# Optimization experiments

Measured on AMD Instinct MI355X. Metric: run time of the kernel, lower is better.

The kernel has to match this reference:

```python
"""Hybrid bidirectional encoder block (Hymba-style parallel head groups).

Each layer: sandwich RMSNorm around (a) a token-mixing sub-layer whose single combined
input projection is partitioned into a Hyena order-2 group (bidirectional implicit long
convolution via FFT between short-conv gates) and a differential-attention group (rotary
q/k, two softmax maps per head, learned lambda), concatenated into one output projection;
and (b) a dense squared-ReLU MLP.

Inputs: x (BATCH, SEQ, D_MODEL) float32 plus per-layer parameters stacked on a leading DEPTH axis.
Output: (BATCH, SEQ, D_MODEL).
"""
import math
import jax
import jax.numpy as jnp
from jax import lax

D_MODEL = 1024
BATCH = 8
SEQ = 4096
DEPTH = 1

HYENA_WIDTH = D_MODEL // 2
ATTN_WIDTH = D_MODEL - HYENA_WIDTH
ATTN_HEAD_DIM = 64
ATTN_HEADS = ATTN_WIDTH // (2 * ATTN_HEAD_DIM)
IN_WIDTH = 3 * HYENA_WIDTH + 3 * ATTN_WIDTH
FILTER_EMB_DIM = 33
FILTER_ORDER = 64
FILTER_TARGET = 1e-2
FILTER_FAST_DECAY_PCT = 0.3
FILTER_SLOW_DECAY_PCT = 1.5
D_FF = 4 * D_MODEL
ROPE_THETA = 10000.0
Q_BLOCK = 128
NORM_EPS = 1e-6
SUBLN_EPS = 1e-5


F32 = jnp.float32


def rms_norm(x, gain, eps=NORM_EPS):
    xf = x.astype(F32)
    y = xf * lax.rsqrt(jnp.mean(xf * xf, axis=-1, keepdims=True) + eps)
    return (y * gain.astype(F32)).astype(x.dtype)


def short_conv_centred(u, w, b):
    L = u.shape[1]
    up = jnp.pad(u, ((0, 0), (1, 1), (0, 0)))
    return up[:, 0:L] * w[0] + up[:, 1:L + 1] * w[1] + up[:, 2:L + 2] * w[2] + b


def hyena_positional_features(L):
    bands = (FILTER_EMB_DIM - 1) // 2
    t = jnp.linspace(0.0, 1.0, L, dtype=F32)[:, None]
    w = (2.0 * math.pi / L) * jnp.arange(L, dtype=F32)[:, None]
    f = jnp.linspace(1e-4, bands - 1, bands, dtype=F32)[None, :]
    fw = f * w
    return jnp.concatenate([t, jnp.cos(fw), -jnp.sin(fw)], axis=-1)


def hyena_decay_window(L):
    t = jnp.linspace(0.0, 1.0, L, dtype=F32)[:, None]
    max_decay = math.log(FILTER_TARGET) / FILTER_FAST_DECAY_PCT
    min_decay = math.log(FILTER_TARGET) / FILTER_SLOW_DECAY_PCT
    deltas = jnp.linspace(min_decay, max_decay, HYENA_WIDTH, dtype=F32)[None, :]
    return jnp.exp(-t * jnp.abs(deltas))


def implicit_filters(z, decay, w1, b1, w2, b2, w3, b3, w4, freq):
    freq = freq.astype(F32)
    h = jnp.sin(freq * (z @ w1.astype(F32) + b1.astype(F32)))
    h = jnp.sin(freq * (h @ w2.astype(F32) + b2.astype(F32)))
    h = jnp.sin(freq * (h @ w3.astype(F32) + b3.astype(F32)))
    h = (h @ w4.astype(F32)).reshape(z.shape[0], 2, HYENA_WIDTH)
    h = h * decay[:, None, :]
    return h[:, 0], h[:, 1]


def fft_conv(u, h):
    L = u.shape[1]
    n = 2 * L
    uf = jnp.fft.rfft(u, n=n, axis=1)
    hf = jnp.fft.rfft(h, n=n, axis=0)
    return jnp.fft.irfft(uf * hf[None], n=n, axis=1)[:, :L]


def bidirectional_long_conv(u, h_fwd, h_bwd, bias):
    u32 = u.astype(F32)
    y_fwd = fft_conv(u32, h_fwd)
    y_bwd = jnp.flip(fft_conv(jnp.flip(u32, axis=1), h_bwd), axis=1)
    return y_fwd + y_bwd + u32 * bias.astype(F32)


def hyena_mixer(u, conv_w, conv_b, h_fwd, h_bwd, filt_bias):
    u = short_conv_centred(u, conv_w, conv_b)
    x0, x1, v = jnp.split(u, 3, axis=-1)
    y = bidirectional_long_conv(v * x1, h_fwd, h_bwd, filt_bias)
    return (y * x0.astype(F32)).astype(u.dtype)


def rope_tables(L):
    inv = ROPE_THETA ** (-jnp.arange(0, ATTN_HEAD_DIM, 2, dtype=F32) / ATTN_HEAD_DIM)
    ang = jnp.arange(L, dtype=F32)[:, None] * inv[None, :]
    ang = jnp.concatenate([ang, ang], axis=-1)
    return jnp.cos(ang), jnp.sin(ang)


def apply_rope(x, cos, sin):
    x = x.astype(F32)
    x1, x2 = jnp.split(x, 2, axis=-1)
    rot = jnp.concatenate([-x2, x1], axis=-1)
    return x * cos[None, :, None, None, :] + rot * sin[None, :, None, None, :]


def differential_attention(q, k, v, lam):
    B, S = q.shape[0], q.shape[1]
    nb = S // Q_BLOCK
    qb = q.reshape(B, nb, Q_BLOCK, ATTN_HEADS, 2, ATTN_HEAD_DIM).transpose(1, 0, 3, 4, 2, 5)
    kt = k.transpose(0, 2, 3, 1, 4)
    vt = v.astype(F32).transpose(0, 2, 1, 3)

    def block(q_blk):
        s = jnp.einsum('bhcqd,bhcsd->bhcqs', q_blk, kt)
        p = jax.nn.softmax(s, axis=-1)
        w = p[:, :, 0] - lam * p[:, :, 1]
        return jnp.einsum('bhqs,bhse->bhqe', w, vt)

    o = lax.map(block, qb)
    return o.transpose(1, 0, 3, 2, 4).reshape(B, S, ATTN_HEADS, 2 * ATTN_HEAD_DIM)


def setup_inputs(seed: int = 0) -> dict:
    key = jax.random.key(seed)
    ks = jax.random.split(key, 32)

    def nrm(k, shape, std):
        return std * jax.random.normal(k, shape, F32)

    def gain(k, n):
        return 1.0 + nrm(k, (DEPTH, n), 0.01)

    return {
        'x': jax.random.normal(ks[0], (BATCH, SEQ, D_MODEL), F32),
        'attn_pre_gain': gain(ks[1], D_MODEL),
        'attn_post_gain': gain(ks[2], D_MODEL),
        'w_in': nrm(ks[3], (DEPTH, D_MODEL, IN_WIDTH), D_MODEL ** -0.5),
        'conv_w': nrm(ks[4], (DEPTH, 3, 3 * HYENA_WIDTH), 3 ** -0.5),
        'conv_b': nrm(ks[5], (DEPTH, 3 * HYENA_WIDTH), 0.02),
        'filt_w1': nrm(ks[6], (DEPTH, FILTER_EMB_DIM, FILTER_ORDER), FILTER_EMB_DIM ** -0.5),
        'filt_b1': nrm(ks[7], (DEPTH, FILTER_ORDER), 0.1),
        'filt_w2': nrm(ks[8], (DEPTH, FILTER_ORDER, FILTER_ORDER), FILTER_ORDER ** -0.5),
        'filt_b2': nrm(ks[9], (DEPTH, FILTER_ORDER), 0.1),
        'filt_w3': nrm(ks[10], (DEPTH, FILTER_ORDER, FILTER_ORDER), FILTER_ORDER ** -0.5),
        'filt_b3': nrm(ks[11], (DEPTH, FILTER_ORDER), 0.1),
        'filt_w4': nrm(ks[12], (DEPTH, FILTER_ORDER, 2 * HYENA_WIDTH), 0.02),
        'filt_freq': 1.0 + nrm(ks[13], (DEPTH, FILTER_ORDER), 0.01),
        'filt_bias': nrm(ks[14], (DEPTH, HYENA_WIDTH), 1.0),
        'lam_q1': nrm(ks[15], (DEPTH, ATTN_HEAD_DIM), 0.1),
        'lam_k1': nrm(ks[16], (DEPTH, ATTN_HEAD_DIM), 0.1),
        'lam_q2': nrm(ks[17], (DEPTH, ATTN_HEAD_DIM), 0.1),
        'lam_k2': nrm(ks[18], (DEPTH, ATTN_HEAD_DIM), 0.1),
        'subln_gain': gain(ks[19], 2 * ATTN_HEAD_DIM),
        'w_out': nrm(ks[20], (DEPTH, HYENA_WIDTH + ATTN_WIDTH, D_MODEL), (HYENA_WIDTH + ATTN_WIDTH) ** -0.5),
        'mlp_pre_gain': gain(ks[21], D_MODEL),
        'mlp_post_gain': gain(ks[22], D_MODEL),
        'w_up': nrm(ks[23], (DEPTH, D_MODEL, D_FF), D_MODEL ** -0.5),
        'w_down': nrm(ks[24], (DEPTH, D_FF, D_MODEL), D_FF ** -0.5),
    }


def reference(x, attn_pre_gain, attn_post_gain, w_in, conv_w, conv_b, filt_w1, filt_b1, filt_w2, filt_b2,
              filt_w3, filt_b3, filt_w4, filt_freq, filt_bias, lam_q1, lam_k1, lam_q2, lam_k2, subln_gain,
              w_out, mlp_pre_gain, mlp_post_gain, w_up, w_down):
    B, S, _ = x.shape
    z = hyena_positional_features(S)
    decay = hyena_decay_window(S)
    cos, sin = rope_tables(S)
    scale = ATTN_HEAD_DIM ** -0.5
    for l in range(DEPTH):
        h = rms_norm(x, attn_pre_gain[l])
        proj = h @ w_in[l]
        u_hy = proj[..., :3 * HYENA_WIDTH]
        q, k, v = jnp.split(proj[..., 3 * HYENA_WIDTH:], 3, axis=-1)

        h_fwd, h_bwd = implicit_filters(z, decay, filt_w1[l], filt_b1[l], filt_w2[l], filt_b2[l],
                                        filt_w3[l], filt_b3[l], filt_w4[l], filt_freq[l])
        y_hy = hyena_mixer(u_hy, conv_w[l], conv_b[l], h_fwd, h_bwd, filt_bias[l])

        q = apply_rope(q.reshape(B, S, ATTN_HEADS, 2, ATTN_HEAD_DIM), cos, sin) * scale
        k = apply_rope(k.reshape(B, S, ATTN_HEADS, 2, ATTN_HEAD_DIM), cos, sin)
        v = v.reshape(B, S, ATTN_HEADS, 2 * ATTN_HEAD_DIM)
        lam_init = 0.8 - 0.6 * math.exp(-0.3 * l)
        lam = (jnp.exp(jnp.sum(lam_q1[l].astype(F32) * lam_k1[l].astype(F32)))
               - jnp.exp(jnp.sum(lam_q2[l].astype(F32) * lam_k2[l].astype(F32))) + lam_init)
        o = differential_attention(q, k, v, lam)
        o = rms_norm(o, subln_gain[l], SUBLN_EPS) * (1.0 - lam_init)
        y_attn = o.reshape(B, S, ATTN_WIDTH).astype(x.dtype)

        mix = jnp.concatenate([y_hy, y_attn], axis=-1) @ w_out[l]
        x = x + rms_norm(mix, attn_post_gain[l])

        h = rms_norm(x, mlp_pre_gain[l])
        y = jnp.square(jax.nn.relu(h @ w_up[l])) @ w_down[l]
        x = x + rms_norm(y, mlp_post_gain[l])
    return x
```

## Files before the change

### kernel.hip

```cpp
#include <hip/hip_runtime.h>
#include <hip/hip_cooperative_groups.h>
#include <cstdio>
#include <cstdint>
#include <cmath>
namespace cg = cooperative_groups;
#ifndef MK_COOP
#define MK_COOP 1
#endif
namespace pg8 {
#define PG8_LAS __attribute__((address_space(3)))
typedef unsigned short bf16_t;
typedef short bf16x8 __attribute__((ext_vector_type(8)));
typedef float f32x4 __attribute__((ext_vector_type(4)));
typedef unsigned u32x4 __attribute__((ext_vector_type(4)));
constexpr int BM = 256, BK = 64, HALF = 128, HTB = HALF * BK * 2  , STAGE_BYTES = 8 * HTB, NXCD = 8, WGM = 8;

__host__ __device__ __forceinline__ int lds_byte(int r, int c) { const int st = (r >> 4) * 2 + (c >> 5), rr = r & 15, cc = c & 31, ob = rr * 64 + cc * 2; return st * 1024 + (ob ^ (((ob >> 9) & 1) << 5)); }
__host__ __device__ __forceinline__ void stage_rc(int b, int& R, int& C) { const int st = b / 1024, sb = b % 1024, swz = sb ^ (((sb >> 9) & 1) << 5); R = (st >> 1) * 16 + swz / 64; C = (st & 1) * 32 + (swz % 64) / 2; }
__host__ __device__ __forceinline__ int perm32(int rho) { const int n = rho >> 4, i = rho & 15; return 8 * (i >> 2) + 4 * n + (i & 3); }

struct Unit { int pm, pn; };
struct Gemm { const bf16_t* A; const bf16_t* Bt; int M, N, K; };

struct StaticOrder {
// ... 307 lines not shown
    {   const int c = tid;
        float af[16], ab[16];
#pragma unroll
        for (int p = 0; p < 16; ++p) { af[p] = 0.f; ab[p] = 0.f; }
#pragma unroll 2
        for (int k = 0; k < 64; ++k) { const float wf = w4[k * 1024 + c], wb = w4[k * 1024 + 512 + c];
#pragma unroll
            for (int p = 0; p < 16; ++p) { const float hv = HA[p * 64 + k]; af[p] += hv * wf; ab[p] += hv * wb; } }
        const float min_decay = -4.605170185988091f / 1.5f, max_decay = -4.605170185988091f / 0.3f;
        const float adelta = fabsf(min_decay + (float)c * ((max_decay - min_decay) / 511.0f));
        bf16* hr = HR + (size_t)c * HRLEN;
#pragma unroll
        for (int p = 0; p < 16; ++p) { const int pos = t0 + p; const float tl = (float)pos * (1.0f / (float)(SEQ - 1)); const float dec = expf(-tl * adelta);
            const float vf = af[p] * dec, vb = ab[p] * dec;
            if (pos == 0) hr[4096] = (bf16)f2bf(vf + vb + fbias[c]);
            else { hr[4096 - pos] = (bf16)f2bf(vf); hr[4096 + pos] = (bf16)f2bf(vb); } }
        if (pg == 0) { hr[0] = 0; for (int i = 8192; i < HRLEN; ++i) hr[i] = 0; }
    }
    __syncthreads();
}

namespace att {
constexpr int KP = 272, VP = 144, KBUF = 64 * KP, VBUF = 128 * VP, VOFF = 2 * KBUF;
constexpr int NT = SEQ / 64;
__device__ __forceinline__ float max3(float a, float b, float c) { return fmaxf(fmaxf(a, b), c); }
__device__ __forceinline__ float fadd_s(float a, float b) { float r; asm("v_add_f32_e32 %0, %1, %2" : "=v"(r) : "v"(a), "v"(b)); return r; }
#define SBAR() __builtin_amdgcn_sched_barrier(0)
__device__ __forceinline__ void v_load(bf16x8 (&vf)[4], const LAS unsigned char* vb, int ks) {
#pragma unroll
    for (int e = 0; e < 4; ++e) vf[e] = *(const LAS bf16x8*)(vb + e * 32 * VP + ks * 32);
}
__device__ __forceinline__ void pv_tile(f32x16 (&o)[4], const u32x4 (&P)[4], bf16x8 (&vf0)[4], const LAS unsigned char* vb) {
    bf16x8 vf1[4];
#pragma unroll
    for (int ks = 0; ks < 4; ++ks) { const bf16x8 pb = __builtin_bit_cast(bf16x8, P[ks]);
        if (ks == 0 || ks == 2) v_load(vf1, vb, ks + 1); else if (ks == 1) v_load(vf0, vb, 2);
        SBAR(); __builtin_amdgcn_s_setprio(1);
#pragma unroll
        for (int e = 0; e < 4; ++e) o[e] = __builtin_amdgcn_mfma_f32_32x32x16_bf16((ks & 1) ? vf1[e] : vf0[e], pb, o[e], 0, 0, 0);
        __builtin_amdgcn_s_setprio(0); SBAR(); }
}
__device__ __forceinline__ float xhalf_max(float v) { auto rr = __builtin_amdgcn_permlane32_swap(__float_as_uint(v), __float_as_uint(v), false, false); return fmaxf(__uint_as_float(rr[0]), __uint_as_float(rr[1])); }
__device__ __forceinline__ float xhalf_sum(float v) { auto rr = __builtin_amdgcn_permlane32_swap(__float_as_uint(v), __float_as_uint(v), false, false); return __uint_as_float(rr[0]) + __uint_as_float(rr[1]); }
constexpr int QOFF = 2 * KBUF + 3 * VBUF;
#define ATT_SLOT(T, PKW, PVW, PKL, PVL) do { const int t = (T); \
        const LAS unsigned char* kst = lds + (t & 1) * KBUF; \
        bf16x8 vf0[4]; \
        if (c == 1 && t > 0) { v_load(vf0, lds + VOFF + vprev + voff, 0); pv_tile(o, P, vf0, lds + VOFF + vprev + voff); } \
        if (t + 1 < NT && VAR != 4) { _Pragma("unroll") for (int i = 0; i < 2; ++i) { PKL[i] = *(const u32x4*)(gk[i] + (size_t)(t + 1) * 8192); PVL[i] = *(const u32x4*)(gv[i] + (size_t)(t + 1) * 8192); } } \
        SBAR(); \
        f32x16 s0, s1; \
        { const LAS unsigned char* kb = kst + r32 * KP + c * 128 + hi * 16; const LAS unsigned char* qb_ = lds + QOFF + wid * 4096 + lane * 16; \
          bf16x8 ka[4], kc2[4], qa[2], qc[2]; \
          qa[0] = *(const LAS bf16x8*)(qb_); qa[1] = *(const LAS bf16x8*)(qb_ + 1024); \
          ka[0] = *(const LAS bf16x8*)(kb); ka[1] = *(const LAS bf16x8*)(kb + 32 * KP); ka[2] = *(const LAS bf16x8*)(kb + 32); ka[3] = *(const LAS bf16x8*)(kb + 32 * KP + 32); \
          SBAR(); \
          qc[0] = *(const LAS bf16x8*)(qb_ + 2048); qc[1] = *(const LAS bf16x8*)(qb_ + 3072); \
          kc2[0] = *(const LAS bf16x8*)(kb + 64); kc2[1] = *(const LAS bf16x8*)(kb + 32 * KP + 64); kc2[2] = *(const LAS bf16x8*)(kb + 96); kc2[3] = *(const LAS bf16x8*)(kb + 32 * KP + 96); \
          __builtin_amdgcn_s_setprio(1); s0 = __builtin_amdgcn_mfma_f32_32x32x16_bf16(ka[0], qa[0], zero16, 0, 0, 0); s1 = __builtin_amdgcn_mfma_f32_32x32x16_bf16(ka[1], qa[0], zero16, 0, 0, 0); \
          s0 = __builtin_amdgcn_mfma_f32_32x32x16_bf16(ka[2], qa[1], s0, 0, 0, 0); s1 = __builtin_amdgcn_mfma_f32_32x32x16_bf16(ka[3], qa[1], s1, 0, 0, 0); \
          SBAR(); \
          s0 = __builtin_amdgcn_mfma_f32_32x32x16_bf16(kc2[0], qc[0], s0, 0, 0, 0); s1 = __builtin_amdgcn_mfma_f32_32x32x16_bf16(kc2[1], qc[0], s1, 0, 0, 0); \
          s0 = __builtin_amdgcn_mfma_f32_32x32x16_bf16(kc2[2], qc[1], s0, 0, 0, 0); s1 = __builtin_amdgcn_mfma_f32_32x32x16_bf16(kc2[3], qc[1], s1, 0, 0, 0); __builtin_amdgcn_s_setprio(0); } \
        if (c == 0) v_load(vf0, lds + VOFF + vcur + voff, 0); \
        SBAR(); \
        float mx = max3(s0[0], s1[0], s0[1]); \
        mx = max3(mx, s1[1], s0[2]); mx = max3(mx, s1[2], s0[3]); mx = max3(mx, s1[3], s0[4]); mx = max3(mx, s1[4], s0[5]); \
        mx = max3(mx, s1[5], s0[6]); mx = max3(mx, s1[6], s0[7]); mx = max3(mx, s1[7], s0[8]); mx = max3(mx, s1[8], s0[9]); \
        mx = max3(mx, s1[9], s0[10]); mx = max3(mx, s1[10], s0[11]); mx = max3(mx, s1[11], s0[12]); mx = max3(mx, s1[12], s0[13]); \
        mx = max3(mx, s1[13], s0[14]); mx = max3(mx, s1[14], s0[15]); mx = fmaxf(mx, s1[15]); \
        mx = xhalf_max(mx); \
        if (t == 0) { if (__any(fabsf(mx) > 8.0f)) { mref = mx; gen = true; } } \
        else if (__any(mx > mref + 8.0f)) { const float mnew = fmaxf(mx, mref); const float al = __builtin_amdgcn_exp2f(mref - mnew); \
            _Pragma("unroll") for (int e = 0; e < 4; ++e) _Pragma("unroll") for (int r = 0; r < 16; ++r) o[e][r] *= al; \
            lsum *= al; mref = mnew; gen = true; } \
        float ps0 = 0.f, ps1 = 0.f; \
        if (gen) { _Pragma("unroll") for (int r = 0; r < 16; ++r) { s0[r] = __builtin_amdgcn_exp2f(s0[r] - mref); s1[r] = __builtin_amdgcn_exp2f(s1[r] - mref); ps0 += s0[r]; ps0 += s1[r]; } } \
        else { _Pragma("unroll") for (int r = 0; r < 16; ++r) { s0[r] = __builtin_amdgcn_exp2f(s0[r]); s1[r] = __builtin_amdgcn_exp2f(s1[r]); ps0 += s0[r]; ps0 += s1[r]; } } \
        lsum += ps0 + ps1; \
        P[0] = (u32x4){cvtpk(s0[0], s0[1]), cvtpk(s0[2], s0[3]), cvtpk(s0[4], s0[5]), cvtpk(s0[6], s0[7])}; \
        P[1] = (u32x4){cvtpk(s0[8], s0[9]), cvtpk(s0[10], s0[11]), cvtpk(s0[12], s0[13]), cvtpk(s0[14], s0[15])}; \
        P[2] = (u32x4){cvtpk(s1[0], s1[1]), cvtpk(s1[2], s1[3]), cvtpk(s1[4], s1[5]), cvtpk(s1[6], s1[7])}; \
        P[3] = (u32x4){cvtpk(s1[8], s1[9]), cvtpk(s1[10], s1[11]), cvtpk(s1[12], s1[13]), cvtpk(s1[14], s1[15])}; \
        if (c == 0) pv_tile(o, P, vf0, lds + VOFF + vcur + voff); \
        if (t + 1 < NT && VAR != 4) { LAS unsigned char* kn = lds + ((t + 1) & 1) * KBUF; LAS unsigned char* vn = lds + vnext; \
            _Pragma("unroll") for (int i = 0; i < 2; ++i) { *(LAS u32x4*)(kn + lk[i]) = PKW[i]; *(LAS u32x4*)(vn + lv[i]) = PVW[i]; } } \
        { const int tmp = vprev; vprev = vcur; vcur = vnext; vnext = tmp; } \
        if (VAR != 3) __syncthreads(); \
    } while (0)
template <int VAR> __device__ __forceinline__ void unit(LAS unsigned char* lds, const bf16* QK, const bf16* KT, const bf16* VT, bf16* MIX, const float* sgain, float lam, int b, int h, int qb) {
    const int tid = threadIdx.x, lane = tid & 63, r32 = lane & 31, hi = lane >> 5; const int wid = __builtin_amdgcn_readfirstlane(tid >> 6);
    const int qsub = wid & 3, c = wid >> 2;
    const size_t rowbase = (size_t)b * SEQ; const int q0 = qb * 128 + qsub * 32;
    { const bf16* qp = QK + (rowbase + q0 + r32) * 512 + h * 128 + c * 64 + hi * 8;
#pragma unroll
      for (int ds = 0; ds < 4; ++ds) *(LAS bf16x8*)(lds + QOFF + wid * 4096 + ds * 1024 + lane * 16) = *(const bf16x8*)(qp + ds * 16); }
    const bf16* gk[2]; const bf16* gv[2]; int lk[2], lv[2];
#pragma unroll
    for (int i = 0; i < 2; ++i) { const int id = tid + NTHR * i; const int kr = id >> 4, kc = id & 15; const int ve = id >> 3, vc = id & 7;
        gk[i] = KT + (size_t)(b * 4 + h) * 64 * 8192 + id * 8; lk[i] = kr * KP + kc * 16;
        gv[i] = VT + (size_t)(b * 4 + h) * 64 * 8192 + id * 8; lv[i] = VOFF + ve * VP + vc * 16; }
    u32x4 pkA[2], pvA[2];
#pragma unroll
    for (int i = 0; i < 2; ++i) { pkA[i] = *(const u32x4*)gk[i]; pvA[i] = *(const u32x4*)gv[i]; }
#pragma unroll
    for (int i = 0; i < 2; ++i) { *(LAS u32x4*)(lds + lk[i]) = pkA[i]; *(LAS u32x4*)(lds + lv[i]) = pvA[i]; }
    __syncthreads();
    f32x16 o[4];
#pragma unroll
    for (int e = 0; e < 4; ++e) o[e] = (f32x16){};
    const f32x16 zero16 = (f32x16){};
    float mref = 0.f, lsum = 0.f; bool gen = false;
    u32x4 P[4];
#pragma unroll
    for (int ks = 0; ks < 4; ++ks) P[ks] = (u32x4){0u, 0u, 0u, 0u};
    int vcur = 0, vprev = 2 * VBUF, vnext = VBUF;
    const int voff = r32 * VP + hi * 16;
    for (int tt = 0; tt < NT; ++tt) {
        ATT_SLOT(tt, pkA, pvA, pkA, pvA);
    }
    if (c == 1) { bf16x8 vf0[4]; v_load(vf0, lds + VOFF + vprev + voff, 0); pv_tile(o, P, vf0, lds + VOFF + vprev + voff); }
    __syncthreads();
    lsum = xhalf_sum(lsum);
    const float sc = (c == 0) ? (1.0f / lsum) : (lam / lsum);
    LAS float* X = (LAS float*)lds + qsub * (128 * 32);
    if (c == 1) {
#pragma unroll
        for (int e = 0; e < 4; ++e)
#pragma unroll
            for (int r = 0; r < 16; ++r) { const int ee = 32 * e + (r & 3) + 8 * (r >> 2) + 4 * hi; X[ee * 32 + r32] = o[e][r] * sc; } }
    __syncthreads();
    if (c == 0) { float ss = 0.f;
#pragma unroll
        for (int e = 0; e < 4; ++e)
#pragma unroll
            for (int r = 0; r < 16; ++r) { const int ee = 32 * e + (r & 3) + 8 * (r >> 2) + 4 * hi; const float v = o[e][r] * sc - X[ee * 32 + r32]; o[e][r] = v; ss += v * v; }
        ss = xhalf_sum(ss);
        const float rs = (1.0f / sqrtf(ss * (1.0f / 128.0f) + SUBLN_EPS)) * 0.8f;
        bf16* op = MIX + (rowbase + q0 + r32) * 1024 + 512 + h * 128;
#pragma unroll
        for (int e = 0; e < 4; ++e)
#pragma unroll
            for (int q4 = 0; q4 < 4; ++q4) { const int ee = 32 * e + 8 * q4 + 4 * hi; const f32x4 g = *(const f32x4*)(sgain + ee);
                u32x2 w; w.x = cvtpk(o[e][4 * q4] * rs * g.x, o[e][4 * q4 + 1] * rs * g.y); w.y = cvtpk(o[e][4 * q4 + 2] * rs * g.z, o[e][4 * q4 + 3] * rs * g.w);
                *(u32x2*)(op + ee) = w; } }
    __syncthreads();
}
}

namespace hy {
constexpr int UP = 264, UBUF = 32 * UP * 2, HRB = HRLEN * 2;
constexpr int NCH = 17;
__device__ __forceinline__ float ldbf(const bf16* p) { return bf2f(*p); }
__device__ __forceinline__ void stage(LAS unsigned char* ub, const bf16* X1, const bf16* V, const float (&w1)[4], const float (&wv)[4], int j, int tid) {
    for (int it = tid; it < 520; it += NTHR) { const int b = it / 65, tt = it - b * 65; const int s0 = 256 * j - 4 + 4 * tt;
        float g[4] = {0.f, 0.f, 0.f, 0.f};
        if (s0 >= 0 && s0 < SEQ) { const bf16* x1p = X1 + (size_t)b * SEQ + s0; const bf16* vp = V + (size_t)b * SEQ + s0;
            const u32x2 xa = *(const u32x2*)x1p, va = *(const u32x2*)vp;
            float xs[6], vs[6];
            xs[0] = (s0 > 0) ? ldbf(x1p - 1) : 0.f; vs[0] = (s0 > 0) ? ldbf(vp - 1) : 0.f;
            xs[5] = (s0 + 4 < SEQ) ? ldbf(x1p + 4) : 0.f; vs[5] = (s0 + 4 < SEQ) ? ldbf(vp + 4) : 0.f;
            xs[1] = bflo(xa.x); xs[2] = bfhi(xa.x); xs[3] = bflo(xa.y); xs[4] = bfhi(xa.y);
            vs[1] = bflo(va.x); vs[2] = bfhi(va.x); vs[3] = bflo(va.y); vs[4] = bfhi(va.y);
#pragma unroll
            for (int i = 0; i < 4; ++i) { const float cx = w1[0] * xs[i] + w1[1] * xs[i + 1] + w1[2] * xs[i + 2] + w1[3]; const float cv = wv[0] * vs[i] + wv[1] * vs[i + 1] + wv[2] * vs[i + 2] + wv[3]; g[i] = cx * cv; } }
        LAS bf16* U = (LAS bf16*)ub;
#pragma unroll
        for (int r = 0; r < 4; ++r)
#pragma unroll
            for (int i = 0; i < 4; ++i) { const int kk = 4 * tt + i - r; if (kk >= 0 && kk < 256) U[(4 * b + r) * UP + kk] = (bf16)f2bf(g[i]); } }
}
__device__ __forceinline__ void channel(LAS unsigned char* lds, const bf16* UVT, const bf16* HR, const float* conv_w, const float* conv_b, bf16* YT, int c) {
    const int tid = threadIdx.x, lane = tid & 63, r32 = lane & 31, hi = lane >> 5; const int wid = __builtin_amdgcn_readfirstlane(tid >> 6);
    const bf16* X0 = UVT + (size_t)c * MTOK; const bf16* X1 = UVT + (size_t)(512 + c) * MTOK; const bf16* V = UVT + (size_t)(1024 + c) * MTOK;
    float w0[4], w1[4], wv[4];
#pragma unroll
    for (int k = 0; k < 3; ++k) { w0[k] = conv_w[k * 1536 + c]; w1[k] = conv_w[k * 1536 + 512 + c]; wv[k] = conv_w[k * 1536 + 1024 + c]; }
    w0[3] = conv_b[c]; w1[3] = conv_b[512 + c]; wv[3] = conv_b[1024 + c];
    for (int i = tid; i < HRB / 16; i += NTHR) ((LAS u32x4*)lds)[i] = ((const u32x4*)(HR + (size_t)c * HRLEN))[i];
    LAS unsigned char* ub0 = lds + HRB;
    stage(ub0, X1, V, w1, wv, 0, tid);
    __syncthreads();
    f32x16 acc[4];
#pragma unroll
    for (int n = 0; n < 4; ++n) acc[n] = (f32x16){};
    const int hb0 = (4096 - 4 * (128 * wid + r32) - 4 + 8 * hi) * 2;
    for (int j = 0; j < NCH; ++j) {
        LAS unsigned char* ucur = ub0 + (j & 1) * UBUF;
        if (j + 1 < NCH) stage(ub0 + ((j + 1) & 1) * UBUF, X1, V, w1, wv, j + 1, tid);
        const int nks = (j < NCH - 1) ? 16 : 1;
        const LAS unsigned char* ua = ucur + r32 * (UP * 2) + hi * 16;
        const LAS unsigned char* hp = lds + hb0 + j * 512;
#pragma unroll 4
        for (int ks = 0; ks < nks; ++ks) { const bf16x8 a = *(const LAS bf16x8*)(ua + ks * 32);
#pragma unroll
            for (int n = 0; n < 4; ++n) { const LAS unsigned char* p = hp + ks * 32 - n * 256; const u32x2 b0 = *(const LAS u32x2*)p, b1 = *(const LAS u32x2*)(p + 8);
                const bf16x8 bb = __builtin_bit_cast(bf16x8, (u32x4){b0.x, b0.y, b1.x, b1.y});
                acc[n] = __builtin_amdgcn_mfma_f32_32x32x16_bf16(a, bb, acc[n], 0, 0, 0); } }
        __syncthreads();
    }
#pragma unroll
    for (int n = 0; n < 4; ++n) { const int t = 4 * (128 * wid + 32 * n + r32);
#pragma unroll
        for (int q = 0; q < 4; ++q) { const int b = 2 * q + hi; const bf16* xp = X0 + (size_t)b * SEQ + t; const u32x2 xa = *(const u32x2*)xp; float xs[6];
            xs[0] = (t > 0) ? ldbf(xp - 1) : 0.f; xs[5] = (t + 4 < SEQ) ? ldbf(xp + 4) : 0.f;
            xs[1] = bflo(xa.x); xs[2] = bfhi(xa.x); xs[3] = bflo(xa.y); xs[4] = bfhi(xa.y);
            float y[4];
#pragma unroll
            for (int i = 0; i < 4; ++i) y[i] = acc[n][4 * q + i] * (w0[0] * xs[i] + w0[1] * xs[i + 1] + w0[2] * xs[i + 2] + w0[3]);
            u32x2 w; w.x = pk2(y[0], y[1]); w.y = pk2(y[2], y[3]);
            *(u32x2*)(YT + (size_t)c * MTOK + (size_t)b * SEQ + t) = w; } }
    __syncthreads();
}
}

#define XB_TMO      128
#define XB_XCNT(j)  (256  + 64 * (j))
#define XB_XSUB(j)  (1280 + 64 * (j))
#define XB_XGEN(j)  (2304 + 64 * (j))
#define XB_TOP      3328
#define XB_TOPGEN   3392
#define XCD_BAR_WORDS 3456
#define XB_SPIN_CAP (1u << 18)

__device__ __forceinline__ unsigned xb_ld(unsigned* p)              { return __hip_atomic_load(p, __ATOMIC_RELAXED, __HIP_MEMORY_SCOPE_AGENT); }
__device__ __forceinline__ unsigned xb_add(unsigned* p, unsigned v) { return __hip_atomic_fetch_add(p, v, __ATOMIC_RELAXED, __HIP_MEMORY_SCOPE_AGENT); }
__device__ __forceinline__ unsigned xb_xcc_id() { return (unsigned)__builtin_amdgcn_s_getreg((3 << 11) | 20) & 0xFu; }
#define XB_SPIN(cond, bar) do { unsigned _sp = 0; while (cond) { __builtin_amdgcn_s_sleep(1); \
    if ((++_sp & 255u) == 0u) { if (xb_ld(&(bar)[XB_TMO])) break; if (_sp > XB_SPIN_CAP) { atomicAdd(&(bar)[XB_TMO], 1u); break; } } } } while (0)

struct XcdBarrier {
    unsigned* bar; unsigned x;
    volatile LAS unsigned* st;
};

__device__ __forceinline__ XcdBarrier xcd_barrier_post(unsigned* bar, volatile LAS unsigned* st) {
    XcdBarrier b; b.bar = bar; b.x = xb_xcc_id(); b.st = st;
    if (threadIdx.x == 0) (void)xb_add(&bar[XB_XCNT(b.x)], 1u);
    return b;
}
__device__ __forceinline__ void xcd_barrier_complete(unsigned* bar, unsigned x, unsigned& nloc, unsigned& nx) {
    const unsigned G = gridDim.x * gridDim.y * gridDim.z;
    unsigned sum, cnt, mine, sp = 0u;
    for (;;) {
        sum = 0u; cnt = 0u; mine = 0u;
#pragma unroll
        for (unsigned j = 0; j < 16; ++j) { const unsigned c = xb_ld(&bar[XB_XCNT(j)]); sum += c; cnt += (c > 0u) ? 1u : 0u; mine = (j == x) ? c : mine; }
        if (sum == G) break;
        __builtin_amdgcn_s_sleep(1);
        if ((++sp & 255u) == 0u) { if (xb_ld(&bar[XB_TMO])) break; if (sp > XB_SPIN_CAP) { atomicAdd(&bar[XB_TMO], 1u); break; } }
    }
    nloc = mine > 0u ? mine : 1u; nx = cnt > 0u ? cnt : 1u;
}

__device__ __forceinline__ void xcd_barrier(const XcdBarrier& b) {
    asm volatile("s_waitcnt vmcnt(0)" ::: "memory");
    __syncthreads();
    if (threadIdx.x == 0) {
        unsigned* bar = b.bar;
        __builtin_amdgcn_s_waitcnt(0);
        unsigned nloc = b.st[0], nx = b.st[1];
        if (nloc == 0u) { xcd_barrier_complete(bar, b.x, nloc, nx); b.st[0] = nloc; b.st[1] = nx; }
        const unsigned old = xb_add(&bar[XB_XSUB(b.x)], 1u);
        const unsigned gen = old / nloc;
        if (old + 1u == (gen + 1u) * nloc) {
            __builtin_amdgcn_fence(__ATOMIC_RELEASE, "agent");
            asm volatile("s_waitcnt vmcnt(0)" ::: "memory");
            const unsigned og = xb_add(&bar[XB_TOP], 1u);
            const unsigned tg = og / nx;
            if (og + 1u == (tg + 1u) * nx) xb_add(&bar[XB_TOPGEN], 1u);
            else XB_SPIN(xb_ld(&bar[XB_TOPGEN]) == tg, bar);
            __builtin_amdgcn_fence(__ATOMIC_ACQUIRE, "agent");
            xb_add(&bar[XB_XGEN(b.x)], 1u);
            asm volatile("s_waitcnt vmcnt(0)" ::: "memory");
        } else {
            XB_SPIN(xb_ld(&bar[XB_XGEN(b.x)]) == gen, bar);
            __builtin_amdgcn_fence(__ATOMIC_ACQUIRE, "agent");
            asm volatile("s_waitcnt vmcnt(0)" ::: "memory");
        }
    }
    __syncthreads();
}

__global__ void __launch_bounds__(NTHR, 2) fwd_kernel(Args a) {
    extern __shared__ __attribute__((aligned(16))) unsigned char lds_raw[];
    LAS unsigned char* lds = (LAS unsigned char*)lds_raw;
    const int tid = threadIdx.x, lane = tid & 63; const int wave = __builtin_amdgcn_readfirstlane(tid >> 6);
    const int G = gridDim.x, bx = blockIdx.x;
    const int gw = bx * NWAVES + wave, NGW = G * NWAVES;
    unsigned char* ws = a.ws;
    bf16* Win_t = (bf16*)(ws + WS_WIN); bf16* Wout_t = (bf16*)(ws + WS_WOUT); bf16* Wup_t = (bf16*)(ws + WS_WUP); bf16* Wdown_t = (bf16*)(ws + WS_WDOWN);
    bf16* HR = (bf16*)(ws + WS_HR); float* ROPE = (float*)(ws + WS_ROPE);
    bf16* XN = (bf16*)(ws + WS_XN); bf16* MO = (bf16*)(ws + WS_MO); bf16* YT = (bf16*)(ws + WS_YT); bf16* UVT = (bf16*)(ws + WS_UVT);
    bf16* QK = (bf16*)(ws + WS_QK); bf16* KT = (bf16*)(ws + WS_KT); bf16* VT = (bf16*)(ws + WS_VT); bf16* MIX = (bf16*)(ws + WS_MIX); bf16* HB = (bf16*)(ws + WS_H);
    const float* x = a.in[0];
    const int lo = a.ph_lo, hi_ph = a.ph_hi;
#if MK_COOP
    cg::grid_group grid = cg::this_grid();
    volatile LAS unsigned* bst = (volatile LAS unsigned*)(lds + 131072 + 64);
    if (tid < 4) bst[tid] = 0u;
    __syncthreads();
    XcdBarrier xbar = xcd_barrier_post((unsigned*)(ws + WS_CTL), bst);
#define SEAM(k) do { if (lo <= (k) && (k) + 1 < hi_ph) { if ((k) == 0) grid.sync(); else xcd_barrier(xbar); } } while (0)
#else
#define SEAM(k) do { } while (0)
#endif
#ifndef PHMASK
#define PHMASK 0x1ff
#endif
#define IN(k) (((PHMASK >> (k)) & 1) && lo <= (k) && (k) < hi_ph)

#ifndef DUP_P0
#define DUP_P0 1
#endif
    if (IN(0)) for (int rep0 = 0; rep0 < DUP_P0; ++rep0) {
        LAS float* scr = (LAS float*)(lds + wave * 16384);
        constexpr int I_IN = (DM / 64) * (NIN / 32), I_OUT = (DM / 64) * (DM / 32), I_UP = (DM / 64) * (DFF / 32), I_DN = (DFF / 64) * (DM / 32);
        for (int it = gw; it < I_IN + I_OUT + I_UP + I_DN; it += NGW) { int r = it;
            if (r < I_IN) { p0_transpose_item<true>(a.in[3], DM, NIN, Win_t, scr, r, lane); continue; } r -= I_IN;
            if (r < I_OUT) { p0_transpose_item<false>(a.in[20], DM, DM, Wout_t, scr, r, lane); continue; } r -= I_OUT;
            if (r < I_UP) { p0_transpose_item<false>(a.in[23], DM, DFF, Wup_t, scr, r, lane); continue; } r -= I_UP;
            p0_transpose_item<false>(a.in[24], DFF, DM, Wdown_t, scr, r, lane); }
        for (int m = gw; m < MTOK; m += NGW) rms_row_to_bf16(x + (size_t)m * DM, a.in[1], XN + (size_t)m * DM, lane);
        for (int i = bx * NTHR + tid; i < SEQ * 32; i += G * NTHR) { const int pos = i >> 5, k = i & 31;
            const float inv = exp2f(-(float)(2 * k) * (13.287712379549449f / 64.0f)); const float ang = (float)pos * inv;
            ROPE[2 * i] = cosf(ang); ROPE[2 * i + 1] = sinf(ang); }
        __syncthreads();
        for (int pg = bx; pg < SEQ / 16; pg += G) filter_item(lds, a, HR, pg, tid);
    }
    SEAM(0);
#ifndef DUP_P1
#define DUP_P1 1
#endif
    if (IN(1)) for (int rep1 = 0; rep1 < DUP_P1; ++rep1) {
        { pg8::Gemm g{Win_t, XN, 2048, MTOK, DM}; pg8::StaticOrder S; S.init(2048, MTOK, G, bx);
          pg8::EpiUV E{UVT, VT};
          pg8::gemm_phase<pg8::EpiUV, pg8::StaticOrder, true, true>(lds, g, S, E); }
        { pg8::Gemm g{XN, Win_t + (size_t)2048 * DM, MTOK, 1024, DM}; pg8::StaticOrder S; S.init(MTOK, 1024, G, bx);
          pg8::EpiRope E{QK, KT, ROPE, QSCALE};
          pg8::gemm_phase<pg8::EpiRope, pg8::StaticOrder, true, true>(lds, g, S, E); }
    }
    SEAM(1);
    if (IN(2)) {
        float lam;
        { const float p1 = a.in[15][lane] * a.in[16][lane], p2 = a.in[17][lane] * a.in[18][lane];
          lam = expf(wave_sum(p1)) - expf(wave_sum(p2)) + 0.2f; }
#ifndef DUP_ATT
#define DUP_ATT 1
#endif
#ifndef DUP_HY
#define DUP_HY 1
#endif
#ifndef ATT_VAR
#define ATT_VAR 0
#endif
        for (int u = bx; u < 1024; u += G) { const int bh = (u & 7) + 8 * (u >> 8), qb = (u >> 3) & 31;
            att::unit<0>(lds, QK, KT, VT, MIX, a.in[19], lam, bh >> 2, bh & 3, qb); }
        if (DUP_ATT > 1)
        for (int u = bx; u < 1024; u += G) { const int bh = (u & 7) + 8 * (u >> 8), qb = (u >> 3) & 31;
            att::unit<ATT_VAR>(lds, QK, KT, VT, MO, a.in[19], lam, bh >> 2, bh & 3, qb); }
        for (int rep = 0; rep < DUP_HY; ++rep)
        for (int c = bx; c < HYW; c += G) hy::channel(lds, UVT, HR, a.in[4], a.in[5], YT, c);
    }
    SEAM(2);
#ifndef DUP_P3
#define DUP_P3 1
#endif
    if (IN(3)) for (int rep3 = 0; rep3 < DUP_P3; ++rep3) {
        LAS unsigned short* scr = (LAS unsigned short*)(lds + wave * 16384);
        for (int it = gw; it < 8 * (MTOK / 64); it += NGW) { const int ct = it & 7, mt = it >> 3; const int c0 = 64 * ct, m0 = 64 * mt;
#pragma unroll
            for (int i = 0; i < 8; ++i) { const int cc = 8 * i + (lane >> 3), mch = lane & 7; const u32x4 v = *(const u32x4*)(YT + (size_t)(c0 + cc) * MTOK + m0 + 8 * mch);
                LAS unsigned* d = (LAS unsigned*)(scr + cc * 66 + 8 * mch); d[0] = v.x; d[1] = v.y; d[2] = v.z; d[3] = v.w; }
            LDS_WAIT(); asm volatile("" ::: "memory");
#pragma unroll
            for (int i = 0; i < 8; ++i) { const int mm = 8 * i + (lane >> 3), cch = lane & 7; const LAS unsigned short* s = scr + (8 * cch) * 66 + mm;
                u32x4 o; o.x = (unsigned)s[0] | ((unsigned)s[66] << 16); o.y = (unsigned)s[2 * 66] | ((unsigned)s[3 * 66] << 16);
                o.z = (unsigned)s[4 * 66] | ((unsigned)s[5 * 66] << 16); o.w = (unsigned)s[6 * 66] | ((unsigned)s[7 * 66] << 16);
                *(u32x4*)(MIX + (size_t)(m0 + mm) * 1024 + c0 + 8 * cch) = o; }
            LDS_WAIT(); asm volatile("" ::: "memory"); }
        __syncthreads();
    }
    SEAM(3);
    if (IN(4)) {
        pg8::Gemm g{MIX, Wout_t, MTOK, DM, DM}; pg8::StaticOrder S; S.init(MTOK, DM, G, bx);
        pg8::EpiBf16<0> E{MO, DM};
        pg8::gemm_phase<pg8::EpiBf16<0>, pg8::StaticOrder, true, true>(lds, g, S, E);
    }
    SEAM(4);
#ifndef DUP_P5
#define DUP_P5 1
#endif
    if (IN(5)) for (int rep5 = 0; rep5 < DUP_P5; ++rep5) {
        const f32x4* gp = (const f32x4*)a.in[2] + lane; const f32x4* gm = (const f32x4*)a.in[21] + lane;
        for (int m = gw; m < MTOK; m += NGW) {
            const f32x4* xr = (const f32x4*)(x + (size_t)m * DM) + lane; const u32x2* mr = (const u32x2*)(MO + (size_t)m * DM) + lane;
            f32x4 v[4], y[4]; float s = 0.f;
#pragma unroll
            for (int j = 0; j < 4; ++j) { v[j] = xr[64 * j]; const u32x2 w = mr[64 * j]; y[j] = (f32x4){bflo(w.x), bfhi(w.x), bflo(w.y), bfhi(w.y)};
                s += (y[j].x * y[j].x + y[j].y * y[j].y) + (y[j].z * y[j].z + y[j].w * y[j].w); }
            const float r = 1.0f / sqrtf(wave_sum(s) * (1.f / DM) + NORM_EPS); float s2 = 0.f;
            f32x4* orow = (f32x4*)(a.out + (size_t)m * DM) + lane;
#pragma unroll
            for (int j = 0; j < 4; ++j) { const f32x4 g = gp[64 * j]; v[j] = v[j] + y[j] * r * g; orow[64 * j] = v[j];
                s2 += (v[j].x * v[j].x + v[j].y * v[j].y) + (v[j].z * v[j].z + v[j].w * v[j].w); }
            const float r2 = 1.0f / sqrtf(wave_sum(s2) * (1.f / DM) + NORM_EPS);
            unsigned long long* o8 = (unsigned long long*)(XN + (size_t)m * DM) + lane;
#pragma unroll
            for (int j = 0; j < 4; ++j) { const f32x4 g = gm[64 * j];
                o8[64 * j] = (unsigned long long)pk2(v[j].x * r2 * g.x, v[j].y * r2 * g.y) | ((unsigned long long)pk2(v[j].z * r2 * g.z, v[j].w * r2 * g.w) << 32); }
        }
    }
    SEAM(5);
#ifndef DUP_P6
#define DUP_P6 1
#endif
    if (IN(6)) for (int rep6 = 0; rep6 < DUP_P6; ++rep6) {
        pg8::Gemm g{XN, Wup_t, MTOK, DFF, DM}; pg8::StaticOrder S; S.init(MTOK, DFF, G, bx);
        pg8::EpiBf16<1> E{HB, DFF};
        pg8::gemm_phase<pg8::EpiBf16<1>, pg8::StaticOrder, true, true>(lds, g, S, E);
    }
    SEAM(6);
    if (IN(7)) {
        pg8::Gemm g{HB, Wdown_t, MTOK, DM, DFF}; pg8::StaticOrder S; S.init(MTOK, DM, G, bx);
        pg8::EpiBf16<0> E{MO, DM};
        pg8::gemm_phase<pg8::EpiBf16<0>, pg8::StaticOrder, true, true>(lds, g, S, E);
    }
    SEAM(7);
    if (IN(8)) {
        const f32x4* gp = (const f32x4*)a.in[22] + lane;
        for (int m = gw; m < MTOK; m += NGW) {
            f32x4* orow = (f32x4*)(a.out + (size_t)m * DM) + lane; const u32x2* mr = (const u32x2*)(MO + (size_t)m * DM) + lane;
            f32x4 v[4], y[4]; float s = 0.f;
#pragma unroll
            for (int j = 0; j < 4; ++j) { v[j] = orow[64 * j]; const u32x2 w = mr[64 * j]; y[j] = (f32x4){bflo(w.x), bfhi(w.x), bflo(w.y), bfhi(w.y)};
                s += (y[j].x * y[j].x + y[j].y * y[j].y) + (y[j].z * y[j].z + y[j].w * y[j].w); }
            const float r = 1.0f / sqrtf(wave_sum(s) * (1.f / DM) + NORM_EPS);
#pragma unroll
            for (int j = 0; j < 4; ++j) { const f32x4 g = gp[64 * j]; orow[64 * j] = v[j] + y[j] * r * g; }
        }
    }
#undef IN
#undef SEAM
}

constexpr int NPHASE = 9;
extern "C" void kernel_launch(void* const* d_in, const int* in_sizes, int n_in, void* d_out, int out_size, void* d_ws, size_t ws_size, hipStream_t stream) {
    static int grid = 0;
    if (grid == 0) {
        if (n_in != 25 || in_sizes[0] != MTOK * DM || out_size != MTOK * DM || ws_size < WS_END) {
            fprintf(stderr, "kernel_launch: unexpected shapes (n_in %d in0 %d out %d ws %zu)\n", n_in, n_in > 0 ? in_sizes[0] : -1, out_size, ws_size); grid = -1; return; }
        int dev = 0, cus = 0, per_cu = 0;
        hipGetDevice(&dev); hipDeviceGetAttribute(&cus, hipDeviceAttributeMultiprocessorCount, dev);
        hipFuncSetAttribute((const void*)fwd_kernel, hipFuncAttributeMaxDynamicSharedMemorySize, LDS_BYTES);
        hipOccupancyMaxActiveBlocksPerMultiprocessor(&per_cu, (const void*)fwd_kernel, NTHR, LDS_BYTES);
        if (per_cu < 1) { fprintf(stderr, "kernel_launch: occupancy query says %d blocks/CU\n", per_cu); per_cu = 1; }
        (void)hipGetLastError();
        grid = cus * 1;
    }
    if (grid < 0) return;
    Args a{};
    for (int i = 0; i < 25; ++i) a.in[i] = (const float*)d_in[i];
    a.out = (float*)d_out; a.ws = (unsigned char*)d_ws;
#if MK_COOP
    a.ph_lo = 0; a.ph_hi = NPHASE;
    if (hipMemsetAsync((unsigned char*)d_ws + WS_CTL, 0, CTL_BYTES, stream) != hipSuccess) { fprintf(stderr, "kernel_launch: memset of the barrier words failed\n"); return; }
    void* args[] = {&a};
    hipError_t e = hipLaunchCooperativeKernel((const void*)fwd_kernel, dim3(grid), dim3(NTHR), args, LDS_BYTES, stream);
    if (e != hipSuccess) fprintf(stderr, "cooperative launch failed: %s (grid %d)\n", hipGetErrorString(e), grid);
#else
    for (int p = 0; p < NPHASE; ++p) { a.ph_lo = p; a.ph_hi = p + 1; hipLaunchKernelGGL(fwd_kernel, dim3(grid), dim3(NTHR), LDS_BYTES, stream, a); }
#endif
}
```

Measured before the change: 1.679 ms.

## Split hyena staging into load/write around MFMA loop and vectorize filter reads

The hyena channel staging is split into a global-load phase issued before the MFMA inner loop and an LDS-write phase after it, so global latency overlaps compute. Each thread now handles one vector of four outputs with branch-free clamped loads instead of a strided loop with scalar LDS stores. The filter is also stored twice in LDS, once shifted by four elements, so the B operand becomes a single aligned 16-byte LDS read instead of two 8-byte reads. This costs extra LDS space and registers for the held loads. A debug duplicate-phase loop is restructured into a preprocessor block.

```diff
diff --git a/kernel.hip b/kernel.hip
--- a/kernel.hip
+++ b/kernel.hip
@@ -483,23 +483,30 @@
 constexpr int UP = 264, UBUF = 32 * UP * 2, HRB = HRLEN * 2;
 constexpr int NCH = 17;
 __device__ __forceinline__ float ldbf(const bf16* p) { return bf2f(*p); }
-__device__ __forceinline__ void stage(LAS unsigned char* ub, const bf16* X1, const bf16* V, const float (&w1)[4], const float (&wv)[4], int j, int tid) {
-    for (int it = tid; it < 520; it += NTHR) { const int b = it / 65, tt = it - b * 65; const int s0 = 256 * j - 4 + 4 * tt;
-        float g[4] = {0.f, 0.f, 0.f, 0.f};
-        if (s0 >= 0 && s0 < SEQ) { const bf16* x1p = X1 + (size_t)b * SEQ + s0; const bf16* vp = V + (size_t)b * SEQ + s0;
-            const u32x2 xa = *(const u32x2*)x1p, va = *(const u32x2*)vp;
-            float xs[6], vs[6];
-            xs[0] = (s0 > 0) ? ldbf(x1p - 1) : 0.f; vs[0] = (s0 > 0) ? ldbf(vp - 1) : 0.f;
-            xs[5] = (s0 + 4 < SEQ) ? ldbf(x1p + 4) : 0.f; vs[5] = (s0 + 4 < SEQ) ? ldbf(vp + 4) : 0.f;
-            xs[1] = bflo(xa.x); xs[2] = bfhi(xa.x); xs[3] = bflo(xa.y); xs[4] = bfhi(xa.y);
-            vs[1] = bflo(va.x); vs[2] = bfhi(va.x); vs[3] = bflo(va.y); vs[4] = bfhi(va.y);
-#pragma unroll
-            for (int i = 0; i < 4; ++i) { const float cx = w1[0] * xs[i] + w1[1] * xs[i + 1] + w1[2] * xs[i + 2] + w1[3]; const float cv = wv[0] * vs[i] + wv[1] * vs[i + 1] + wv[2] * vs[i + 2] + wv[3]; g[i] = cx * cv; } }
-        LAS bf16* U = (LAS bf16*)ub;
-#pragma unroll
-        for (int r = 0; r < 4; ++r)
-#pragma unroll
-            for (int i = 0; i < 4; ++i) { const int kk = 4 * tt + i - r; if (kk >= 0 && kk < 256) U[(4 * b + r) * UP + kk] = (bf16)f2bf(g[i]); } }
+struct StageRegs { u32x2 xa, xb, va, vb; unsigned short xm, vm; };
+__device__ __forceinline__ void stage_load(StageRegs& R, const bf16* X1, const bf16* V, int j, int tid) {
+    const int b = tid >> 6, tt = tid & 63; const int S0 = 256 * j + 4 * tt - 4;
+    const bool okA = (S0 >= 0 && S0 < SEQ), okB = (S0 + 4 < SEQ), okM = (S0 >= 1 && S0 <= SEQ);
+    const size_t ia = (size_t)b * SEQ + (okA ? S0 : 0), ib = (size_t)b * SEQ + (okB ? S0 + 4 : 0), im = (size_t)b * SEQ + (okM ? S0 - 1 : 0);
+    R.xa = *(const u32x2*)(X1 + ia); R.xb = *(const u32x2*)(X1 + ib); R.xm = X1[im];
+    R.va = *(const u32x2*)(V + ia); R.vb = *(const u32x2*)(V + ib); R.vm = V[im];
+}
+__device__ __forceinline__ void stage_write(LAS unsigned char* ub, const StageRegs& R, const float (&w1)[4], const float (&wv)[4], int j, int tid) {
+    const int b = tid >> 6, tt = tid & 63; const int S0 = 256 * j + 4 * tt - 4;
+    const bool okA = (S0 >= 0 && S0 < SEQ), okB = (S0 + 4 < SEQ), okM = (S0 >= 1 && S0 <= SEQ);
+    float xs[9], vs[9];
+    xs[0] = okM ? bf2f(R.xm) : 0.f; vs[0] = okM ? bf2f(R.vm) : 0.f;
+    xs[1] = okA ? bflo(R.xa.x) : 0.f; xs[2] = okA ? bfhi(R.xa.x) : 0.f; xs[3] = okA ? bflo(R.xa.y) : 0.f; xs[4] = okA ? bfhi(R.xa.y) : 0.f;
+    xs[5] = okB ? bflo(R.xb.x) : 0.f; xs[6] = okB ? bfhi(R.xb.x) : 0.f; xs[7] = okB ? bflo(R.xb.y) : 0.f; xs[8] = okB ? bfhi(R.xb.y) : 0.f;
+    vs[1] = okA ? bflo(R.va.x) : 0.f; vs[2] = okA ? bfhi(R.va.x) : 0.f; vs[3] = okA ? bflo(R.va.y) : 0.f; vs[4] = okA ? bfhi(R.va.y) : 0.f;
+    vs[5] = okB ? bflo(R.vb.x) : 0.f; vs[6] = okB ? bfhi(R.vb.x) : 0.f; vs[7] = okB ? bflo(R.vb.y) : 0.f; vs[8] = okB ? bfhi(R.vb.y) : 0.f;
+    float g[7];
+#pragma unroll
+    for (int i = 0; i < 7; ++i) { const float cx = w1[0] * xs[i] + w1[1] * xs[i + 1] + w1[2] * xs[i + 2] + w1[3]; const float cv = wv[0] * vs[i] + wv[1] * vs[i + 1] + wv[2] * vs[i + 2] + wv[3];
+        g[i] = ((i < 4) ? okA : okB) ? cx * cv : 0.f; }
+#pragma unroll
+    for (int r = 0; r < 4; ++r) { u32x2 w; w.x = pk2(g[r], g[r + 1]); w.y = pk2(g[r + 2], g[r + 3]);
+        *(LAS u32x2*)(ub + ((4 * b + r) * UP + 4 * tt) * 2) = w; }
 }
 __device__ __forceinline__ void channel(LAS unsigned char* lds, const bf16* UVT, const bf16* HR, const float* conv_w, const float* conv_b, bf16* YT, int c) {
     const int tid = threadIdx.x, lane = tid & 63, r32 = lane & 31, hi = lane >> 5; const int wid = __builtin_amdgcn_readfirstlane(tid >> 6);
@@ -508,33 +515,37 @@
 #pragma unroll
     for (int k = 0; k < 3; ++k) { w0[k] = conv_w[k * 1536 + c]; w1[k] = conv_w[k * 1536 + 512 + c]; wv[k] = conv_w[k * 1536 + 1024 + c]; }
     w0[3] = conv_b[c]; w1[3] = conv_b[512 + c]; wv[3] = conv_b[1024 + c];
-    for (int i = tid; i < HRB / 16; i += NTHR) ((LAS u32x4*)lds)[i] = ((const u32x4*)(HR + (size_t)c * HRLEN))[i];
-    LAS unsigned char* ub0 = lds + HRB;
-    stage(ub0, X1, V, w1, wv, 0, tid);
+    for (int i = tid; i < HRB / 16; i += NTHR) { const bf16* src = HR + (size_t)c * HRLEN + 8 * i; ((LAS u32x4*)lds)[i] = *(const u32x4*)src;
+        const u32x2 lo = *(const u32x2*)(src + 4); const u32x2 hi2 = (8 * i + 8 < HRLEN) ? *(const u32x2*)(src + 8) : (u32x2){0u, 0u};
+        ((LAS u32x4*)(lds + HRB))[i] = (u32x4){lo.x, lo.y, hi2.x, hi2.y}; }
+    LAS unsigned char* ub0 = lds + 2 * HRB;
+    StageRegs SR;
+    stage_load(SR, X1, V, 0, tid); stage_write(ub0, SR, w1, wv, 0, tid);
     __syncthreads();
     f32x16 acc[4];
 #pragma unroll
     for (int n = 0; n < 4; ++n) acc[n] = (f32x16){};
-    const int hb0 = (4096 - 4 * (128 * wid + r32) - 4 + 8 * hi) * 2;
+    const int idx0 = 4096 - 4 * (128 * wid + r32) - 4 + 8 * hi;
+    const int hb0 = (r32 & 1) ? idx0 * 2 : HRB + (idx0 - 4) * 2;
     for (int j = 0; j < NCH; ++j) {
         LAS unsigned char* ucur = ub0 + (j & 1) * UBUF;
-        if (j + 1 < NCH) stage(ub0 + ((j + 1) & 1) * UBUF, X1, V, w1, wv, j + 1, tid);
+        if (j + 1 < NCH) stage_load(SR, X1, V, j + 1, tid);
         const int nks = (j < NCH - 1) ? 16 : 1;
         const LAS unsigned char* ua = ucur + r32 * (UP * 2) + hi * 16;
         const LAS unsigned char* hp = lds + hb0 + j * 512;
 #pragma unroll 4
         for (int ks = 0; ks < nks; ++ks) { const bf16x8 a = *(const LAS bf16x8*)(ua + ks * 32);
 #pragma unroll
-            for (int n = 0; n < 4; ++n) { const LAS unsigned char* p = hp + ks * 32 - n * 256; const u32x2 b0 = *(const LAS u32x2*)p, b1 = *(const LAS u32x2*)(p + 8);
-                const bf16x8 bb = __builtin_bit_cast(bf16x8, (u32x4){b0.x, b0.y, b1.x, b1.y});
+            for (int n = 0; n < 4; ++n) { const bf16x8 bb = *(const LAS bf16x8*)(hp + ks * 32 - n * 256);
                 acc[n] = __builtin_amdgcn_mfma_f32_32x32x16_bf16(a, bb, acc[n], 0, 0, 0); } }
+        if (j + 1 < NCH) stage_write(ub0 + ((j + 1) & 1) * UBUF, SR, w1, wv, j + 1, tid);
         __syncthreads();
     }
 #pragma unroll
     for (int n = 0; n < 4; ++n) { const int t = 4 * (128 * wid + 32 * n + r32);
 #pragma unroll
         for (int q = 0; q < 4; ++q) { const int b = 2 * q + hi; const bf16* xp = X0 + (size_t)b * SEQ + t; const u32x2 xa = *(const u32x2*)xp; float xs[6];
-            xs[0] = (t > 0) ? ldbf(xp - 1) : 0.f; xs[5] = (t + 4 < SEQ) ? ldbf(xp + 4) : 0.f;
+            { const float xm = ldbf(xp - ((t > 0) ? 1 : 0)), xq = ldbf(xp + ((t + 4 < SEQ) ? 4 : 0)); xs[0] = (t > 0) ? xm : 0.f; xs[5] = (t + 4 < SEQ) ? xq : 0.f; }
             xs[1] = bflo(xa.x); xs[2] = bfhi(xa.x); xs[3] = bflo(xa.y); xs[4] = bfhi(xa.y);
             float y[4];
 #pragma unroll
@@ -663,7 +674,7 @@
 #ifndef DUP_P1
 #define DUP_P1 1
 #endif
-    if (IN(1)) for (int rep1 = 0; rep1 < DUP_P1; ++rep1) {
+    if (IN(1)) {
         { pg8::Gemm g{Win_t, XN, 2048, MTOK, DM}; pg8::StaticOrder S; S.init(2048, MTOK, G, bx);
           pg8::EpiUV E{UVT, VT};
           pg8::gemm_phase<pg8::EpiUV, pg8::StaticOrder, true, true>(lds, g, S, E); }
@@ -671,6 +682,16 @@
           pg8::EpiRope E{QK, KT, ROPE, QSCALE};
           pg8::gemm_phase<pg8::EpiRope, pg8::StaticOrder, true, true>(lds, g, S, E); }
     }
+#if DUP_P1 == 2
+    if (IN(1)) {
+        { pg8::Gemm g{Win_t, XN, 2048, MTOK, DM}; pg8::StaticOrder S; S.init(2048, MTOK, G, bx);
+          pg8::EpiUV E{UVT, VT};
+          pg8::gemm_phase<pg8::EpiUV, pg8::StaticOrder, true, true>(lds, g, S, E); }
+        { pg8::Gemm g{XN, Win_t + (size_t)2048 * DM, MTOK, 1024, DM}; pg8::StaticOrder S; S.init(MTOK, 1024, G, bx);
+          pg8::EpiRope E{QK, KT, ROPE, QSCALE};
+          pg8::gemm_phase<pg8::EpiRope, pg8::StaticOrder, true, true>(lds, g, S, E); }
+    }
+#endif
     SEAM(1);
     if (IN(2)) {
         float lam;
```

New measurement: 1.609 ms. 4.2% less time.
